# Kernel tuning notes

Hardware: AMD Instinct MI355X
Metric: run time of the kernel (lower is better)

Reference implementation:

```python
"""Hybrid streaming-encoder block (Hymba-style parallel head groups).

Each layer: sandwich RMSNorm around one mixer sub-layer. A single combined input
projection feeds two head groups that read the same normalised input:
  group A: stick-breaking attention (8 heads x 64, strictly causal, no positions)
  group B: mLSTM matrix memory (4 heads x 128, chunkwise-parallel, stabilised)
Each group has a SiLU gate path of its own width (Mamba-style widening); the
gated group outputs are concatenated and sent through one output projection,
post-normed and added to the residual. Then a per-layer input embedding p[i]
is projected to D_MODEL, gated by sigmoid(residual) and added.

Inputs:  x (BATCH, SEQ, D_MODEL), p (DEPTH, BATCH, SEQ, 256), per-layer weights.
Output:  (BATCH, SEQ, D_MODEL).
"""
import jax, jax.numpy as jnp
from jax import lax

D_MODEL = 1024
BATCH = 8
SEQ = 4096
DEPTH = 1

CHUNK = 64
SB_BLOCK = 128
PLE_DIM = 256
MIX_WIDTH = D_MODEL
SB_WIDTH = MIX_WIDTH // 2
ML_WIDTH = MIX_WIDTH - SB_WIDTH
SB_HEADS = 8
ML_HEADS = 4
CONV_K = 4
EPS = 1e-6
SPLIT_SIZES = (SB_WIDTH, SB_WIDTH, SB_WIDTH, SB_WIDTH, ML_WIDTH, ML_WIDTH, ML_WIDTH, ML_WIDTH, ML_WIDTH, ML_HEADS, ML_HEADS)
N_IN = 4 * SB_WIDTH + 5 * ML_WIDTH + 2 * ML_HEADS


def _rmsnorm(x, w):
    xf = x.astype(jnp.float32)
    y = xf * lax.rsqrt(jnp.mean(xf * xf, axis=-1, keepdims=True) + EPS)
    return (y * w.astype(jnp.float32)).astype(x.dtype)


def _head_rmsnorm(y, w, n_heads):
    b, s, width = y.shape
    yf = y.astype(jnp.float32).reshape(b, s, n_heads, width // n_heads)
    yf = yf * lax.rsqrt(jnp.mean(yf * yf, axis=-1, keepdims=True) + EPS)
    return (yf.reshape(b, s, width) * w.astype(jnp.float32)).astype(y.dtype)


def _split_cols(u):
    bounds = []
    acc = 0
    for size in SPLIT_SIZES[:-1]:
        acc += size
        bounds.append(acc)
    return jnp.split(u, bounds, axis=-1)


def _split_heads(u, n_heads):
    b, s, width = u.shape
    return u.reshape(b, s, n_heads, width // n_heads).transpose(0, 2, 1, 3)


def _merge_heads(u):
    b, h, s, d = u.shape
    return u.transpose(0, 2, 1, 3).reshape(b, s, h * d)


def _causal_conv(u, w, bias):
    s = u.shape[1]
    k = w.shape[0]
    up = jnp.pad(u, ((0, 0), (k - 1, 0), (0, 0)))
    out = bias
    for j in range(k):
        out = out + w[j] * up[:, j:j + s]
    return out


def _stick_breaking_attention(q, k, v):
    s = q.shape[2]
    d = q.shape[3]
    scale = d ** -0.5
    outs = []
    for blk in range(s // SB_BLOCK):
        q0 = blk * SB_BLOCK
        k_end = q0 + SB_BLOCK
        qb = q[:, :, q0:k_end]
        kb = k[:, :, :k_end]
        vb = v[:, :, :k_end]
        z = jnp.einsum('bhqd,bhkd->bhqk', qb, kb).astype(jnp.float32) * scale
        t_pos = q0 + jnp.arange(SB_BLOCK)[:, None]
        s_pos = jnp.arange(k_end)[None, :]
        strict = s_pos < t_pos
        log_beta = jax.nn.log_sigmoid(z)
        log_keep = jnp.where(strict, log_beta - z, 0.0)
        after = lax.cumsum(log_keep, axis=3, reverse=True) - log_keep
        a = jnp.where(strict, jnp.exp(log_beta + after), 0.0)
        outs.append(jnp.einsum('bhqk,bhkd->bhqd', a, vb.astype(jnp.float32)))
    return jnp.concatenate(outs, axis=2).astype(q.dtype)


def _mlstm_chunkwise(q, k, v, i_pre, f_pre):
    out_dtype = q.dtype
    f32 = jnp.float32
    bsz, nh, s, d = q.shape
    nc = s // CHUNK

    def chunks(t):
        return t.astype(f32).reshape(bsz, nh, nc, CHUNK, d)

    q = chunks(q)
    k = chunks(k) * (d ** -0.5)
    v = chunks(v)
    ig = i_pre.astype(f32).transpose(0, 2, 1).reshape(bsz, nh, nc, CHUNK)
    lf = jax.nn.log_sigmoid(f_pre.astype(f32)).transpose(0, 2, 1).reshape(bsz, nh, nc, CHUNK)
    b = jnp.cumsum(lf, axis=-1)
    b_last = b[..., -1]

    g = b_last[..., None] - b + ig
    m_loc = jnp.max(g, axis=-1)
    w_loc = jnp.exp(g - m_loc[..., None])
    c_loc = jnp.einsum('bhcs,bhcsv,bhcsd->bhcvd', w_loc, v, k)
    n_loc = jnp.einsum('bhcs,bhcsd->bhcd', w_loc, k)

    def step(carry, xs):
        c_st, n_st, m_st = carry
        bl, ml, cl, nl = xs
        m_new = jnp.maximum(bl + m_st, ml)
        a = jnp.exp(bl + m_st - m_new)
        gg = jnp.exp(ml - m_new)
        c_new = a[..., None, None] * c_st + gg[..., None, None] * cl
        n_new = a[..., None] * n_st + gg[..., None] * nl
        return (c_new, n_new, m_new), (c_st, n_st, m_st)

    init = (jnp.zeros((bsz, nh, d, d), f32), jnp.zeros((bsz, nh, d), f32), jnp.zeros((bsz, nh), f32))
    xs = (jnp.moveaxis(b_last, 2, 0), jnp.moveaxis(m_loc, 2, 0), jnp.moveaxis(c_loc, 2, 0), jnp.moveaxis(n_loc, 2, 0))
    _, (c_prev, n_prev, m_prev) = lax.scan(step, init, xs)
    c_prev = jnp.moveaxis(c_prev, 0, 2)
    n_prev = jnp.moveaxis(n_prev, 0, 2)
    m_prev = jnp.moveaxis(m_prev, 0, 2)

    causal = jnp.tril(jnp.ones((CHUNK, CHUNK), dtype=bool))
    d_log = jnp.where(causal, b[..., :, None] - b[..., None, :] + ig[..., None, :], -jnp.inf)
    m_t = jnp.maximum(b + m_prev[..., None], jnp.max(d_log, axis=-1))
    w_intra = jnp.exp(d_log - m_t[..., None])
    scores = jnp.einsum('bhcld,bhcsd->bhcls', q, k) * w_intra
    carry_scale = jnp.exp(b + m_prev[..., None] - m_t)
    num = jnp.einsum('bhcls,bhcsv->bhclv', scores, v) + carry_scale[..., None] * jnp.einsum('bhcld,bhcvd->bhclv', q, c_prev)
    den = jnp.sum(scores, axis=-1) + carry_scale * jnp.einsum('bhcld,bhcd->bhcl', q, n_prev)
    h = num / jnp.maximum(jnp.abs(den), jnp.exp(-m_t))[..., None]
    return h.reshape(bsz, nh, s, d).astype(out_dtype)


def setup_inputs(seed: int = 0) -> dict:
    key = jax.random.key(seed)
    ks = jax.random.split(key, 15)
    nrm = jax.random.normal
    f32 = jnp.float32
    return {
        'x': nrm(ks[0], (BATCH, SEQ, D_MODEL), f32),
        'p': nrm(ks[1], (DEPTH, BATCH, SEQ, PLE_DIM), f32),
        'pre_norm_w': 1.0 + 0.05 * nrm(ks[2], (DEPTH, D_MODEL), f32),
        'w_in': nrm(ks[3], (DEPTH, D_MODEL, N_IN), f32) * D_MODEL ** -0.5,
        'ml_conv_w': nrm(ks[4], (DEPTH, CONV_K, 2 * ML_WIDTH), f32) * CONV_K ** -0.5,
        'ml_conv_b': 0.02 * nrm(ks[5], (DEPTH, 2 * ML_WIDTH), f32),
        'ml_i_bias': 0.1 * nrm(ks[6], (DEPTH, ML_HEADS), f32),
        'ml_f_bias': jnp.linspace(3.0, 6.0, ML_HEADS, dtype=f32)[None, :] + 0.01 * nrm(ks[7], (DEPTH, ML_HEADS), f32),
        'sb_norm_w': 1.0 + 0.05 * nrm(ks[8], (DEPTH, SB_WIDTH), f32),
        'ml_norm_w': 1.0 + 0.05 * nrm(ks[9], (DEPTH, ML_WIDTH), f32),
        'w_out': nrm(ks[10], (DEPTH, MIX_WIDTH, D_MODEL), f32) * MIX_WIDTH ** -0.5,
        'post_norm_w': 1.0 + 0.05 * nrm(ks[11], (DEPTH, D_MODEL), f32),
        'ple_w_up': nrm(ks[12], (DEPTH, PLE_DIM, D_MODEL), f32) * PLE_DIM ** -0.5,
        'ple_w_gate': nrm(ks[13], (DEPTH, D_MODEL, D_MODEL), f32) * D_MODEL ** -0.5,
        'ple_b_gate': 0.02 * nrm(ks[14], (DEPTH, D_MODEL), f32),
    }


def reference(x, p, pre_norm_w, w_in, ml_conv_w, ml_conv_b, ml_i_bias, ml_f_bias, sb_norm_w, ml_norm_w, w_out, post_norm_w, ple_w_up, ple_w_gate, ple_b_gate):
    h = x
    for i in range(DEPTH):
        u = _rmsnorm(h, pre_norm_w[i])
        proj = u @ w_in[i]
        sb_q, sb_k, sb_v, sb_z, ml_q, ml_k, ml_v, ml_o, ml_z, ml_i, ml_f = _split_cols(proj)

        y_sb = _stick_breaking_attention(_split_heads(sb_q, SB_HEADS), _split_heads(sb_k, SB_HEADS), _split_heads(sb_v, SB_HEADS))
        y_sb = _head_rmsnorm(_merge_heads(y_sb), sb_norm_w[i], SB_HEADS) * jax.nn.silu(sb_z)

        qk = jax.nn.silu(_causal_conv(jnp.concatenate([ml_q, ml_k], axis=-1), ml_conv_w[i], ml_conv_b[i]))
        ml_q, ml_k = jnp.split(qk, 2, axis=-1)
        y_ml = _mlstm_chunkwise(_split_heads(ml_q, ML_HEADS), _split_heads(ml_k, ML_HEADS), _split_heads(ml_v, ML_HEADS), ml_i + ml_i_bias[i], ml_f + ml_f_bias[i])
        y_ml = jax.nn.sigmoid(ml_o) * _merge_heads(y_ml)
        y_ml = _head_rmsnorm(y_ml, ml_norm_w[i], ML_HEADS) * jax.nn.silu(ml_z)

        y = jnp.concatenate([y_sb, y_ml], axis=-1) @ w_out[i]
        h = h + _rmsnorm(y, post_norm_w[i])

        gate = jax.nn.sigmoid(h @ ple_w_gate[i] + ple_b_gate[i])
        h = h + gate * (p[i] @ ple_w_up[i])
    return h
```

## Files before the change

kernel.hip:

```cpp
#include <hip/hip_runtime.h>
#include <hip/hip_cooperative_groups.h>
#include <cstdio>
#include <cstdint>
namespace cg = cooperative_groups;

namespace pg8 {
#define PG8_LAS __attribute__((address_space(3)))
typedef unsigned short bf16_t;
typedef short bf16x8 __attribute__((ext_vector_type(8)));
typedef float f32x4 __attribute__((ext_vector_type(4)));
typedef unsigned u32x4 __attribute__((ext_vector_type(4)));
constexpr int BM = 256, BK = 64, HALF = 128, HTB = HALF * BK * 2  , STAGE_BYTES = 8 * HTB, NXCD = 8, WGM = 8;

__host__ __device__ __forceinline__ int lds_byte(int r, int c) { const int st = (r >> 4) * 2 + (c >> 5), rr = r & 15, cc = c & 31, ob = rr * 64 + cc * 2; return st * 1024 + (ob ^ (((ob >> 9) & 1) << 5)); }
__host__ __device__ __forceinline__ void stage_rc(int b, int& R, int& C) { const int st = b / 1024, sb = b % 1024, swz = sb ^ (((sb >> 9) & 1) << 5); R = (st >> 1) * 16 + swz / 64; C = (st & 1) * 32 + (swz % 64) / 2; }
__host__ __device__ __forceinline__ int perm32(int rho) { const int n = rho >> 4, i = rho & 15; return 8 * (i >> 2) + 4 * n + (i & 3); }

struct Unit { int pm, pn; };
struct Gemm { const bf16_t* A; const bf16_t* Bt; int M, N, K; };

struct StaticOrder {
    int nM, nN, nwg, G, c;
    __host__ __device__ void init(int M, int N, int G_, int c_) { nM = M / BM; nN = N / BM; nwg = nM * nN; G = G_; c = c_; }
    __host__ __device__ bool next(int i, Unit& u) const {
// ... 133 lines not shown
            PG8_WAIT_V(6); PG8_BAR; PG8_MMA(1, 1, At, B1); PG8_BAR;
            }
        }
        if constexpr (ALIGN_EPI) { if (wr == 0) PG8_BAR; }
        if constexpr (!Epi::AFTER_DRAIN) { E(acc, cur, wr, wc, fr, fq); S.done(cur); }
        if (!has_next) break;
#pragma unroll
        for (int a = 0; a < 2; ++a)
#pragma unroll
            for (int b = 0; b < 2; ++b)
#pragma unroll
                for (int m = 0; m < 4; ++m)
#pragma unroll
                    for (int n = 0; n < 2; ++n) acc[a][b][m][n] = (f32x4){0.f, 0.f, 0.f, 0.f};
        cur = nxt; cA = nA; cB = nB; ++ui;
        if constexpr (ALIGN_EPI) { if (wr == 1) PG8_BAR; }
    }
    PG8_WAIT_V(0);
    if constexpr (!ALIGN_EPI) { if (wr == 0) PG8_BAR; }
    PG8_BAR;
    if constexpr (Epi::AFTER_DRAIN) { E.fused(acc, cur, wr, wc, fr, fq, lds, wid, lane); S.done(cur); }
#undef PG8_SA
#undef PG8_SB
#undef PG8_STAGE
#undef PG8_LDA
#undef PG8_LDB
#undef PG8_MMA
#undef PG8_WAIT_V
#undef PG8_WAIT_L
#undef PG8_BAR
#undef PG8_SCHED
}
}
#define LAS __attribute__((address_space(3)))
typedef unsigned short bf16;
typedef unsigned v4u __attribute__((ext_vector_type(4)));
typedef unsigned v2u __attribute__((ext_vector_type(2)));
typedef float f32x4 __attribute__((ext_vector_type(4)));
typedef short bf16x8 __attribute__((ext_vector_type(8)));
typedef short s16x4 __attribute__((ext_vector_type(4)));
typedef float f32x16 __attribute__((ext_vector_type(16)));
constexpr int DM = 1024, NB = 8, SEQ = 4096, MTOK = NB * SEQ, NIN = 4616, NPROJ = 4608, PLE = 256;
constexpr int C_SBQ = 0, C_SBK = 512, C_SBV = 1024, C_SBZ = 1536, C_MLQ = 2048, C_MLK = 2560, C_MLV = 3072, C_MLO = 3584, C_MLZ = 4096;
constexpr float EPS = 1e-6f;
constexpr size_t MiB = 1u << 20;
constexpr size_t WS_WIN = 1 * MiB, WS_WOUT = 10 * MiB, WS_WGATE = 12 * MiB, WS_WUP = 14 * MiB, WS_GATES = 15 * MiB;
constexpr size_t WS_U = 16 * MiB;
constexpr size_t WS_PROJ = 80 * MiB;
constexpr size_t WS_PU = 368 * MiB, WS_PB = 432 * MiB, WS_QKC = 448 * MiB, WS_END = 512 * MiB;
constexpr int LDS_BYTES = 147456;

__device__ __forceinline__ unsigned f2bf(float f) { unsigned u = __builtin_bit_cast(unsigned, f); return (u + 0x7fffu + ((u >> 16) & 1u)) >> 16; }
__device__ __forceinline__ unsigned pk2(float lo, float hi) { return f2bf(lo) | (f2bf(hi) << 16); }
__device__ __forceinline__ float bflo(unsigned w) { return __builtin_bit_cast(float, w << 16); }
__device__ __forceinline__ float bfhi(unsigned w) { return __builtin_bit_cast(float, w & 0xffff0000u); }
__device__ __forceinline__ float bf1(bf16 v) { return __builtin_bit_cast(float, ((unsigned)v) << 16); }
__device__ __forceinline__ float wave_sum(float v) {
#pragma unroll
    for (int o = 1; o < 64; o <<= 1) v += __shfl_xor(v, o);
    return v;
}
__device__ __forceinline__ float sigmoidf_(float x) { return 1.f / (1.f + __expf(-x)); }
__device__ __forceinline__ float siluf_(float x) { return x / (1.f + __expf(-x)); }
#define LDS_WAIT() asm volatile("s_waitcnt lgkmcnt(0)" ::: "memory")

__device__ __forceinline__ void p0_transpose_item(const float* W, int K, int pitch, int nblk, bf16* WT, LAS float* scr, int item, int lane) {
    const int kb = item / nblk, nb = item % nblk, k0 = 64 * kb, n0 = 32 * nb;
#pragma unroll 8
    for (int i = 0; i < 32; ++i) { const int kk = 2 * i + (lane >> 5); scr[kk * 33 + (lane & 31)] = W[(size_t)(k0 + kk) * pitch + n0 + (lane & 31)]; }
    LDS_WAIT(); asm volatile("" ::: "memory");
    const int c = lane & 7;
#pragma unroll
    for (int j = 0; j < 4; ++j) { const int n = (lane >> 3) + 8 * j; const LAS float* s = scr + (8 * c) * 33 + n;
        v4u o; o.x = pk2(s[0 * 33], s[1 * 33]); o.y = pk2(s[2 * 33], s[3 * 33]); o.z = pk2(s[4 * 33], s[5 * 33]); o.w = pk2(s[6 * 33], s[7 * 33]);
        *(v4u*)(WT + (size_t)(n0 + n) * K + k0 + 8 * c) = o; }
    LDS_WAIT(); asm volatile("" ::: "memory");
}

struct EpiGate {
    static constexpr bool PERM = true, AFTER_DRAIN = false;
    float* out; const bf16* pu; const float* bias;
    __device__ __forceinline__ void operator()(const pg8::f32x4 (&acc)[2][2][4][2], const pg8::Unit& u, int wr, int wc, int fr, int fq) const {
        const int row0 = u.pm * 256 + wr * 64 + fr, col0 = u.pn * 256 + wc * 32 + 8 * fq;
#pragma unroll
        for (int ai = 0; ai < 2; ++ai)
#pragma unroll
            for (int m = 0; m < 4; ++m) { const size_t ro = (size_t)(row0 + ai * 128 + m * 16) * DM;
#pragma unroll
                for (int bj = 0; bj < 2; ++bj) { const int c = col0 + bj * 128;
                    const f32x4 b0 = *(const f32x4*)(bias + c), b1 = *(const f32x4*)(bias + c + 4);
                    const f32x4 h0 = *(const f32x4*)(out + ro + c), h1 = *(const f32x4*)(out + ro + c + 4);
                    const v4u pw = *(const v4u*)(pu + ro + c);
                    const f32x4 v0 = acc[ai][bj][m][0] + b0, v1 = acc[ai][bj][m][1] + b1;
                    f32x4 o0, o1;
                    o0[0] = h0[0] + sigmoidf_(v0[0]) * bflo(pw.x); o0[1] = h0[1] + sigmoidf_(v0[1]) * bfhi(pw.x);
                    o0[2] = h0[2] + sigmoidf_(v0[2]) * bflo(pw.y); o0[3] = h0[3] + sigmoidf_(v0[3]) * bfhi(pw.y);
                    o1[0] = h1[0] + sigmoidf_(v1[0]) * bflo(pw.z); o1[1] = h1[1] + sigmoidf_(v1[1]) * bfhi(pw.z);
                    o1[2] = h1[2] + sigmoidf_(v1[2]) * bflo(pw.w); o1[3] = h1[3] + sigmoidf_(v1[3]) * bfhi(pw.w);
                    *(f32x4*)(out + ro + c) = o0; *(f32x4*)(out + ro + c + 4) = o1; } }
    }
};

struct Args { const float* in[15]; float* out; unsigned char* ws; };
struct Ctx {
    LAS unsigned char* lds; int tid, lane, wave, gw, NGW;
    const float *x, *p, *pre_w, *w_in, *conv_w, *conv_b, *i_bias, *f_bias, *sb_w, *ml_w, *w_out, *post_w, *w_up, *w_gate, *b_gate;
    float* out; bf16 *WT_IN, *WT_OUT, *WT_GATE, *WT_UP, *U, *Y, *HB, *PROJ, *Y2, *PU, *PB, *QKC; float* GATES;
};

__device__ __forceinline__ void phase0(Ctx& F) {
    {
        LAS float* scr = (LAS float*)(F.lds + F.wave * 16384);
        constexpr int I_IN = 16 * 144, I_O = 16 * 32, I_G = 16 * 32, I_U = 4 * 32, NIT = I_IN + I_O + I_G + I_U;
        for (int it = F.gw; it < NIT; it += F.NGW) {
            int r = it;
            if (r < I_IN) { p0_transpose_item(F.w_in, DM, NIN, 144, F.WT_IN, scr, r, F.lane); continue; } r -= I_IN;
            if (r < I_O) { p0_transpose_item(F.w_out, DM, DM, 32, F.WT_OUT, scr, r, F.lane); continue; } r -= I_O;
            if (r < I_G) { p0_transpose_item(F.w_gate, DM, DM, 32, F.WT_GATE, scr, r, F.lane); continue; } r -= I_G;
            p0_transpose_item(F.w_up, PLE, DM, 32, F.WT_UP, scr, r, F.lane);
        }
    }
    __syncthreads();
    LAS float* Wg = (LAS float*)F.lds;
    for (int e = F.tid; e < 1024 * 8; e += 512) Wg[e] = F.w_in[(size_t)(e >> 3) * NIN + NPROJ + (e & 7)];
    __syncthreads();
    {
        f32x4 pw[4];
#pragma unroll
        for (int j = 0; j < 4; ++j) pw[j] = *((const f32x4*)F.pre_w + F.lane + 64 * j);
        f32x4 ib = *(const f32x4*)F.i_bias, fb = *(const f32x4*)F.f_bias;
        f32x4 vn[4];
        { const f32x4* xr = (const f32x4*)(F.x + (size_t)F.gw * DM) + F.lane;
#pragma unroll
          for (int j = 0; j < 4; ++j) vn[j] = xr[64 * j]; }
        for (int m = F.gw; m < MTOK; m += F.NGW) {
            f32x4 v[4];
#pragma unroll
            for (int j = 0; j < 4; ++j) v[j] = vn[j];
            if (m + F.NGW < MTOK) { const f32x4* xr = (const f32x4*)(F.x + (size_t)(m + F.NGW) * DM) + F.lane;
#pragma unroll
                for (int j = 0; j < 4; ++j) vn[j] = xr[64 * j]; }
            float s = 0.f;
#pragma unroll
            for (int j = 0; j < 4; ++j) s += (v[j].x * v[j].x + v[j].y * v[j].y) + (v[j].z * v[j].z + v[j].w * v[j].w);
            const float rstd = 1.0f / sqrtf(wave_sum(s) * (1.f / DM) + EPS);
            float g[8];
#pragma unroll
            for (int i = 0; i < 8; ++i) g[i] = 0.f;
            unsigned long long* o8 = (unsigned long long*)(F.U + (size_t)m * DM) + F.lane;
#pragma unroll
            for (int j = 0; j < 4; ++j) {
                const f32x4 u = v[j] * rstd * pw[j];
                o8[64 * j] = (unsigned long long)pk2(u.x, u.y) | ((unsigned long long)pk2(u.z, u.w) << 32);
#pragma unroll
                for (int e = 0; e < 4; ++e) { const LAS f32x4* wg = (const LAS f32x4*)(Wg + (256 * j + 4 * F.lane + e) * 8); const f32x4 a = wg[0], b = wg[1]; const float ue = u[e];
                    g[0] += ue * a.x; g[1] += ue * a.y; g[2] += ue * a.z; g[3] += ue * a.w; g[4] += ue * b.x; g[5] += ue * b.y; g[6] += ue * b.z; g[7] += ue * b.w; }
            }
#pragma unroll
            for (int i = 0; i < 8; ++i) g[i] = wave_sum(g[i]);
            if (F.lane == 0) {
                f32x4 gi, gf;
#pragma unroll
                for (int i = 0; i < 4; ++i) { gi[i] = g[i] + ib[i]; const float fp = g[4 + i] + fb[i];
                    gf[i] = fp >= 0.f ? -log1pf(expf(-fp)) : fp - log1pf(expf(fp)); }
                *(f32x4*)(F.GATES + (size_t)m * 8) = gi; *(f32x4*)(F.GATES + (size_t)m * 8 + 4) = gf;
            }
        }
    }
    for (size_t e = (size_t)(blockIdx.x * 512 + F.tid) * 8; e < (size_t)MTOK * PLE; e += (size_t)gridDim.x * 512 * 8) {
        const f32x4 a = *(const f32x4*)(F.p + e), b = *(const f32x4*)(F.p + e + 4);
        v4u o; o.x = pk2(a.x, a.y); o.y = pk2(a.z, a.w); o.z = pk2(b.x, b.y); o.w = pk2(b.z, b.w);
        *(v4u*)(F.PB + e) = o;
    }
}

__device__ __forceinline__ void phase_conv(Ctx& F) {
    const size_t NITEM = (size_t)MTOK * 128;
    for (size_t it = (size_t)blockIdx.x * 512 + F.tid; it < NITEM; it += (size_t)gridDim.x * 512) {
        const int row = (int)(it >> 7), c0 = (int)(it & 127) * 8, t = row & (SEQ - 1);
        float acc[8];
#pragma unroll
        for (int e = 0; e < 8; ++e) acc[e] = F.conv_b[c0 + e];
// ... 175 lines not shown
        for (int i = 0; i < 16; ++i) { o[0][i] = 0.f; o[1][i] = 0.f; }
        float R = 0.f;
        for (int it = kt; it >= 0; --it) {
            const int k0 = 64 * it;
            asm volatile("" ::: "memory");
#pragma unroll
            for (int i = 0; i < 8; ++i) *(LAS v4u*)(vt + (8 * i + (lane >> 3)) * VP + 16 * (lane & 7)) = vr[i];
            asm volatile("" ::: "memory");
            bf16x8 kc[2][4];
#pragma unroll
            for (int hh = 0; hh < 2; ++hh)
#pragma unroll
                for (int d0 = 0; d0 < 4; ++d0) kc[hh][d0] = kf[hh][d0];
            if (it > 0) LOAD_KV(kf, vr, k0 - 64);
            const bool first = (it == kt);
            const bool do_hi = !first || (k0 + 32 <= q0 + 30);
            f32x16 p0, p1;
#pragma unroll
            for (int i = 0; i < 16; ++i) { p0[i] = 0.f; p1[i] = 0.f; }
#pragma unroll
            for (int d0 = 0; d0 < 4; ++d0) p0 = __builtin_amdgcn_mfma_f32_32x32x16_bf16(kc[0][d0], qr[d0], p0, 0, 0, 0);
            if (do_hi) {
#pragma unroll
                for (int d0 = 0; d0 < 4; ++d0) p1 = __builtin_amdgcn_mfma_f32_32x32x16_bf16(kc[1][d0], qr[d0], p1, 0, 0, 0);
                if (first) sb_half<true>(p1, R, k0 + 32 + 4 * hi, t, hi); else sb_half<false>(p1, R, k0 + 32 + 4 * hi, t, hi);
            }
            const bool do_lo = !(do_hi && __all(R < -151.f));
            if (do_lo) { if (first) sb_half<true>(p0, R, k0 + 4 * hi, t, hi); else sb_half<false>(p0, R, k0 + 4 * hi, t, hi); }
#pragma unroll
            for (int hh = 1; hh >= 0; --hh) {
                if (hh == 1 && !do_hi) continue;
                if (hh == 0 && !do_lo) continue;
#pragma unroll
                for (int s = 0; s < 2; ++s) {
                    const bf16x8 pa = pack8(hh ? p1 : p0, s);
#pragma unroll
                    for (int dh = 0; dh < 2; ++dh) {
                        const LAS unsigned char* vb = vt + troff + (32 * hh + 16 * s) * VP + 64 * dh;
                        const s16x4 lo = vtr(vb), hi4 = vtr(vb + 8 * VP);
                        const bf16x8 vf = {lo[0], lo[1], lo[2], lo[3], hi4[0], hi4[1], hi4[2], hi4[3]};
                        o[dh] = __builtin_amdgcn_mfma_f32_32x32x16_bf16(pa, vf, o[dh], 0, 0, 0);
                    }
                }
            }
            if (!do_lo || __all(R < -151.f)) break;
        }
#undef LOAD_KV
        asm volatile("" ::: "memory");
        LAS float* os = (LAS float*)vt;
#pragma unroll
        for (int dh = 0; dh < 2; ++dh)
#pragma unroll
            for (int i = 0; i < 16; ++i) os[((i & 3) + 8 * (i >> 2) + 4 * hi) * 65 + 32 * dh + r32] = o[dh][i];
        asm volatile("" ::: "memory");
        const int q = lane >> 1, hf = lane & 1;
        float ov[32]; float ss = 0.f;
#pragma unroll
        for (int e = 0; e < 32; ++e) { ov[e] = os[q * 65 + 32 * hf + e]; ss += ov[e] * ov[e]; }
        ss += __shfl_xor(ss, 1);
        const float rstd = 1.0f / sqrtf(ss * (1.f / 64.f) + EPS);
        const size_t row = (size_t)b * SEQ + q0 + q;
        const int c0 = h * 64 + 32 * hf;
#pragma unroll
        for (int c = 0; c < 4; ++c) {
            const v4u zr = *(const v4u*)(F.PROJ + row * NPROJ + C_SBZ + c0 + 8 * c);
            const f32x4 w0 = *(const f32x4*)(F.sb_w + c0 + 8 * c), w1 = *(const f32x4*)(F.sb_w + c0 + 8 * c + 4);
            v4u w;
            w.x = pk2(ov[8 * c + 0] * rstd * w0.x * siluf_(bflo(zr.x)), ov[8 * c + 1] * rstd * w0.y * siluf_(bfhi(zr.x)));
            w.y = pk2(ov[8 * c + 2] * rstd * w0.z * siluf_(bflo(zr.y)), ov[8 * c + 3] * rstd * w0.w * siluf_(bfhi(zr.y)));
            w.z = pk2(ov[8 * c + 4] * rstd * w1.x * siluf_(bflo(zr.z)), ov[8 * c + 5] * rstd * w1.y * siluf_(bfhi(zr.z)));
            w.w = pk2(ov[8 * c + 6] * rstd * w1.z * siluf_(bflo(zr.w)), ov[8 * c + 7] * rstd * w1.w * siluf_(bfhi(zr.w)));
            *(v4u*)(F.Y + row * DM + c0 + 8 * c) = w;
        }
        asm volatile("" ::: "memory");
    }
}
constexpr int SL_N = 16384, SL_SC = 16512, SL_STRIDE = 16640;
__device__ __forceinline__ v4u scale8(v4u r, float s) {
    v4u o; o.x = cvtpk(bflo(r.x) * s, bfhi(r.x) * s); o.y = cvtpk(bflo(r.y) * s, bfhi(r.y) * s); o.z = cvtpk(bflo(r.z) * s, bfhi(r.z) * s); o.w = cvtpk(bflo(r.w) * s, bfhi(r.w) * s); return o;
}
template <int PASS> __device__ __forceinline__ void mlstm_fast(Ctx& F, float* SLOC) {
    constexpr int PT = 272, SP = 144, HP = 129;
    constexpr int L_Q = 0, L_K = 17408, L_V = 34816, L_VW = 52224, L_S = 69632, L_H = 78848, L_SC = 111872;
    LAS unsigned char* L = F.lds;
    LAS float* su = (LAS float*)(L + L_SC); LAS float* sM = su + 64; LAS float* sb = su + 128; LAS bf16* swb = (LAS bf16*)(su + 192);
    LAS float* Hs = (LAS float*)(L + L_H);
    int tid_ = F.tid; asm volatile("" : "+v"(tid_));
    const int tid = tid_, lane = tid & 63, w = __builtin_amdgcn_readfirstlane(tid >> 6), fr = lane & 15, fq = lane >> 4, tq = fr >> 2, tp = fr & 3;
    const int srow = tid >> 3, sc8 = tid & 7, v0 = 16 * w;
    const int nunits = PASS == 1 ? NB * 4 * 7 : NB * 4 * 8;
    for (int unit = blockIdx.x; unit < nunits; unit += gridDim.x) {
        int bh, seg; if (PASS == 1) { bh = unit / 7; seg = unit % 7; } else { bh = unit >> 3; seg = unit & 7; }
        const int b = bh >> 2, h = bh & 3;
        const size_t row0 = (size_t)b * SEQ + (size_t)seg * 512;
        f32x4 X[8], Xn[8];
#pragma unroll
        for (int t = 0; t < 8; ++t) { X[t] = (f32x4){0.f, 0.f, 0.f, 0.f}; Xn[t] = (f32x4){0.f, 0.f, 0.f, 0.f}; }
        float m_prev = PASS == 1 ? -1e30f : 0.f, bsum = 0.f;
        if (PASS == 2) {
            for (int j = 0; j < seg; ++j) {
                const float* S = SLOC + (size_t)(bh * 7 + j) * SL_STRIDE;
                const float mloc = S[SL_SC], Bs = S[SL_SC + 1];
                const float m_new = fmaxf(Bs + m_prev, mloc), fa = __expf(Bs + m_prev - m_new), fg = __expf(mloc - m_new);
#pragma unroll
                for (int t = 0; t < 8; ++t) { const f32x4 cl = *(const f32x4*)(S + (size_t)(t * 512 + tid) * 4); X[t] = X[t] * fa + cl * fg;
                    const f32x4 nl = *(const f32x4*)(S + SL_N + 16 * t + 4 * fq); Xn[t] = Xn[t] * fa + nl * fg; }
                m_prev = m_new;
            }
        }
        v4u pq0, pq1, pk0, pk1, pv0, pv1; float pig, plf;
#define MPREF(c_) do { const size_t rg_ = row0 + (size_t)(c_) * 64 + srow; \
            const bf16* qk_ = F.QKC + rg_ * 1024 + h * 128 + 8 * sc8; const bf16* vv_ = F.PROJ + rg_ * NPROJ + C_MLV + h * 128 + 8 * sc8; \
            if (PASS == 2) { pq0 = *(const v4u*)(qk_); pq1 = *(const v4u*)(qk_ + 64); } \
            pk0 = *(const v4u*)(qk_ + 512); pk1 = *(const v4u*)(qk_ + 512 + 64); pv0 = *(const v4u*)(vv_); pv1 = *(const v4u*)(vv_ + 64); \
            const float* gg_ = F.GATES + (row0 + (size_t)(c_) * 64 + lane) * 8; pig = gg_[h]; plf = gg_[4 + h]; } while (0)
        MPREF(0);
        for (int c = 0; c < 8; ++c) {
            const size_t rowc = row0 + (size_t)c * 64;
            __syncthreads();
            float bc = plf;
#pragma unroll
            for (int o = 1; o < 64; o <<= 1) { const float t_ = __shfl_up(bc, o); if (lane >= o) bc += t_; }
            const float u = pig - bc; float pm = u;
#pragma unroll
            for (int o = 1; o < 64; o <<= 1) { const float t_ = __shfl_up(pm, o); if (lane >= o) pm = fmaxf(pm, t_); }
            const float Mv = fmaxf(m_prev, pm), M63 = __shfl(Mv, 63), blast = __shfl(bc, 63);
            const float wgt = __expf(u - M63);
            if (w == 0) { su[lane] = u; sM[lane] = Mv; sb[lane] = bc; swb[lane] = (bf16)(cvtpk(wgt, 0.f) & 0xffffu); }
            const float wrow = __shfl(wgt, srow);
            *(LAS v4u*)(L + L_K + srow * PT + 16 * sc8) = pk0; *(LAS v4u*)(L + L_K + srow * PT + 16 * (sc8 + 8)) = pk1;
            *(LAS v4u*)(L + L_VW + srow * PT + 16 * sc8) = scale8(pv0, wrow); *(LAS v4u*)(L + L_VW + srow * PT + 16 * (sc8 + 8)) = scale8(pv1, wrow);
            if (PASS == 2) {
                *(LAS v4u*)(L + L_Q + srow * PT + 16 * sc8) = pq0; *(LAS v4u*)(L + L_Q + srow * PT + 16 * (sc8 + 8)) = pq1;
                *(LAS v4u*)(L + L_V + srow * PT + 16 * sc8) = pv0; *(LAS v4u*)(L + L_V + srow * PT + 16 * (sc8 + 8)) = pv1;
            }
            if (c + 1 < 8) MPREF(c + 1);
            __syncthreads();
            if (PASS == 2) {
                const int lt = w & 3, sp = w >> 2;
#pragma unroll
                for (int si = 0; si < 2; ++si) {
                    const int st = 2 * sp + si;
                    f32x4 acc = (f32x4){0.f, 0.f, 0.f, 0.f};
                    if (st <= lt) {
#pragma unroll
                        for (int ks = 0; ks < 4; ++ks) {
                            const bf16x8 ak = *(const LAS bf16x8*)(L + L_K + (16 * st + fr) * PT + (32 * ks + 8 * fq) * 2);
                            const bf16x8 bq = *(const LAS bf16x8*)(L + L_Q + (16 * lt + fr) * PT + (32 * ks + 8 * fq) * 2);
                            acc = __builtin_amdgcn_mfma_f32_16x16x32_bf16(ak, bq, acc, 0, 0, 0);
                        }
                        const f32x4 us = *(const LAS f32x4*)(su + 16 * st + 4 * fq); const float Ml = sM[16 * lt + fr];
                        const int l = 16 * lt + fr, s0 = 16 * st + 4 * fq;
#pragma unroll
                        for (int j = 0; j < 4; ++j) acc[j] = (s0 + j <= l) ? acc[j] * __expf(us[j] - Ml) : 0.f;
                    }
                    v2u pw; pw.x = cvtpk(acc[0], acc[1]); pw.y = cvtpk(acc[2], acc[3]);
                    *(LAS v2u*)(L + L_S + (16 * lt + fr) * SP + (16 * st + 4 * fq) * 2) = pw;
                }
                __syncthreads();
                f32x4 num[4], den[4];
#pragma unroll
                for (int i = 0; i < 4; ++i) { num[i] = (f32x4){0.f, 0.f, 0.f, 0.f}; den[i] = (f32x4){0.f, 0.f, 0.f, 0.f}; }
#pragma unroll
                for (int kk = 0; kk < 4; ++kk) {
                    v4u bsw, bnw;
                    bsw.x = cvtpk(X[2 * kk][0], X[2 * kk][1]); bsw.y = cvtpk(X[2 * kk][2], X[2 * kk][3]); bsw.z = cvtpk(X[2 * kk + 1][0], X[2 * kk + 1][1]); bsw.w = cvtpk(X[2 * kk + 1][2], X[2 * kk + 1][3]);
                    bnw.x = cvtpk(Xn[2 * kk][0], Xn[2 * kk][1]); bnw.y = cvtpk(Xn[2 * kk][2], Xn[2 * kk][3]); bnw.z = cvtpk(Xn[2 * kk + 1][0], Xn[2 * kk + 1][1]); bnw.w = cvtpk(Xn[2 * kk + 1][2], Xn[2 * kk + 1][3]);
                    const bf16x8 bs = __builtin_bit_cast(bf16x8, bsw), bn = __builtin_bit_cast(bf16x8, bnw);
#pragma unroll
                    for (int i = 0; i < 4; ++i) {
                        const LAS unsigned char* qa = L + L_Q + (16 * i + fr) * PT + (32 * kk + 4 * fq) * 2;
                        const v2u lo = *(const LAS v2u*)qa, hi = *(const LAS v2u*)(qa + 32);
                        const v4u aw = {lo.x, lo.y, hi.x, hi.y}; const bf16x8 aq = __builtin_bit_cast(bf16x8, aw);
                        num[i] = __builtin_amdgcn_mfma_f32_16x16x32_bf16(aq, bs, num[i], 0, 0, 0);
                        den[i] = __builtin_amdgcn_mfma_f32_16x16x32_bf16(aq, bn, den[i], 0, 0, 0);
                    }
                    __builtin_amdgcn_sched_barrier(0);
                }
#pragma unroll
                for (int i = 0; i < 4; ++i) { const f32x4 Ml = *(const LAS f32x4*)(sM + 16 * i + 4 * fq);
#pragma unroll
                    for (int j = 0; j < 4; ++j) { const float cs = __expf(m_prev - Ml[j]); num[i][j] *= cs; den[i][j] *= cs; } }
                const v4u onesw = {0x3f803f80u, 0x3f803f80u, 0x3f803f80u, 0x3f803f80u}; const bf16x8 ones = __builtin_bit_cast(bf16x8, onesw);
#pragma unroll
                for (int ks = 0; ks < 2; ++ks) {
                    const LAS unsigned char* vb = L + L_V + (32 * ks + 8 * fq + tq) * PT + (v0 + 4 * tp) * 2;
                    const s16x4 lo = vtr(vb), hi4 = vtr(vb + 4 * PT);
                    const bf16x8 bv = {lo[0], lo[1], lo[2], lo[3], hi4[0], hi4[1], hi4[2], hi4[3]};
#pragma unroll
                    for (int i = 0; i < 4; ++i) {
                        if (32 * ks > 16 * i + 15) continue;
                        const bf16x8 as = *(const LAS bf16x8*)(L + L_S + (16 * i + fr) * SP + (32 * ks + 8 * fq) * 2);
                        num[i] = __builtin_amdgcn_mfma_f32_16x16x32_bf16(as, bv, num[i], 0, 0, 0);
                        den[i] = __builtin_amdgcn_mfma_f32_16x16x32_bf16(as, ones, den[i], 0, 0, 0);
                    }
                }
#pragma unroll
                for (int i = 0; i < 4; ++i) { const f32x4 Ml = *(const LAS f32x4*)(sM + 16 * i + 4 * fq), bl = *(const LAS f32x4*)(sb + 16 * i + 4 * fq);
#pragma unroll
                    for (int j = 0; j < 4; ++j) Hs[(16 * i + 4 * fq + j) * HP + v0 + fr] = num[i][j] / fmaxf(fabsf(den[i][j]), __expf(-(bl[j] + Ml[j]))); }
            }
            {
                const float a = __expf(m_prev - M63);
#pragma unroll
                for (int t = 0; t < 8; ++t) { X[t] *= a; Xn[t] *= a; }
#pragma unroll
                for (int ks = 0; ks < 2; ++ks) {
                    const LAS unsigned char* vb = L + L_VW + (32 * ks + 8 * fq + tq) * PT + (v0 + 4 * tp) * 2;
                    const s16x4 lo = vtr(vb), hi4 = vtr(vb + 4 * PT);
                    const bf16x8 bv = {lo[0], lo[1], lo[2], lo[3], hi4[0], hi4[1], hi4[2], hi4[3]};
                    const bf16x8 bw = *(const LAS bf16x8*)(swb + 32 * ks + 8 * fq);
#pragma unroll
                    for (int t = 0; t < 8; ++t) {
                        const LAS unsigned char* kb = L + L_K + (32 * ks + 8 * fq + tq) * PT + (16 * t + 4 * tp) * 2;
                        const s16x4 klo = vtr(kb), khi = vtr(kb + 4 * PT);
                        const bf16x8 ak = {klo[0], klo[1], klo[2], klo[3], khi[0], khi[1], khi[2], khi[3]};
                        X[t] = __builtin_amdgcn_mfma_f32_16x16x32_bf16(ak, bv, X[t], 0, 0, 0);
                        Xn[t] = __builtin_amdgcn_mfma_f32_16x16x32_bf16(ak, bw, Xn[t], 0, 0, 0);
                        if (t & 1) __builtin_amdgcn_sched_barrier(0);
                    }
                }
                m_prev = blast + M63; bsum += blast;
            }
            if (PASS == 2) {
                v4u po0, po1, pz0, pz1;
                { const bf16* oz = F.PROJ + (rowc + srow) * NPROJ + h * 128 + 16 * sc8;
                  po0 = *(const v4u*)(oz + C_MLO); po1 = *(const v4u*)(oz + C_MLO + 8); pz0 = *(const v4u*)(oz + C_MLZ); pz1 = *(const v4u*)(oz + C_MLZ + 8); }
                __syncthreads();
                const unsigned ow[8] = {po0.x, po0.y, po0.z, po0.w, po1.x, po1.y, po1.z, po1.w}, zw[8] = {pz0.x, pz0.y, pz0.z, pz0.w, pz1.x, pz1.y, pz1.z, pz1.w};
                float yv[16]; float ss = 0.f;
#pragma unroll
                for (int e = 0; e < 8; ++e) { const float h0 = Hs[srow * HP + 16 * sc8 + 2 * e], h1 = Hs[srow * HP + 16 * sc8 + 2 * e + 1];
                    yv[2 * e] = sigmoidf_(bflo(ow[e])) * h0; yv[2 * e + 1] = sigmoidf_(bfhi(ow[e])) * h1; ss += yv[2 * e] * yv[2 * e] + yv[2 * e + 1] * yv[2 * e + 1]; }
                ss += __shfl_xor(ss, 1); ss += __shfl_xor(ss, 2); ss += __shfl_xor(ss, 4);
                const float rstd = 1.0f / sqrtf(ss * (1.f / 128.f) + EPS);
                const float* nw = F.ml_w + h * 128 + 16 * sc8;
                unsigned outw[8];
#pragma unroll
                for (int e = 0; e < 8; ++e) outw[e] = pk2(yv[2 * e] * rstd * nw[2 * e] * siluf_(bflo(zw[e])), yv[2 * e + 1] * rstd * nw[2 * e + 1] * siluf_(bfhi(zw[e])));
                bf16* yp = F.Y + (rowc + srow) * DM + 512 + h * 128 + 16 * sc8;
                *(v4u*)yp = (v4u){outw[0], outw[1], outw[2], outw[3]}; *(v4u*)(yp + 8) = (v4u){outw[4], outw[5], outw[6], outw[7]};
            }
        }
#undef MPREF
        if (PASS == 1) {
            float* S = SLOC + (size_t)(bh * 7 + seg) * SL_STRIDE;
#pragma unroll
            for (int t = 0; t < 8; ++t) { *(f32x4*)(S + (size_t)(t * 512 + tid) * 4) = X[t]; if (w == 0 && fr == 0) *(f32x4*)(S + SL_N + 16 * t + 4 * fq) = Xn[t]; }
            if (tid == 0) { S[SL_SC] = m_prev; S[SL_SC + 1] = bsum; }
        }
        __syncthreads();
    }
}
#define MIXERS(F) do { attn_fast(F, nullptr); mlstm_fast<1>(F, (float*)(args.ws + WS_PB)); GRID_SEAM(); mlstm_fast<2>(F, (float*)(args.ws + WS_PB)); } while (0)
#define GRID_SEAM() xcd_barrier(xbar)
#define GRID_SEAM_() xcd_barrier(xbar)
#ifndef REP_SYNC
#define REP_SYNC 0
#endif
#ifndef REP_P0
#define REP_P0 1
#endif
#ifndef REP_P1
#define REP_P1 1
#endif
#ifndef REP_P3
#define REP_P3 1
#endif
__global__ void __launch_bounds__(512, 2) fwd_kernel(Args args) {
    extern __shared__ __attribute__((aligned(16))) unsigned char lds_raw[];
    cg::grid_group grid = cg::this_grid();
    Ctx F;
    F.lds = (LAS unsigned char*)lds_raw;
    F.tid = threadIdx.x; F.lane = F.tid & 63; F.wave = __builtin_amdgcn_readfirstlane(F.tid >> 6);
    F.gw = blockIdx.x * 8 + F.wave; F.NGW = gridDim.x * 8;
    F.x = args.in[0]; F.p = args.in[1]; F.pre_w = args.in[2]; F.w_in = args.in[3]; F.conv_w = args.in[4]; F.conv_b = args.in[5]; F.i_bias = args.in[6]; F.f_bias = args.in[7];
    F.sb_w = args.in[8]; F.ml_w = args.in[9]; F.w_out = args.in[10]; F.post_w = args.in[11]; F.w_up = args.in[12]; F.w_gate = args.in[13]; F.b_gate = args.in[14];
    F.out = args.out; unsigned char* ws = args.ws;
    F.WT_IN = (bf16*)(ws + WS_WIN); F.WT_OUT = (bf16*)(ws + WS_WOUT); F.WT_GATE = (bf16*)(ws + WS_WGATE); F.WT_UP = (bf16*)(ws + WS_WUP); F.GATES = (float*)(ws + WS_GATES);
    F.U = (bf16*)(ws + WS_U); F.Y = F.U; F.HB = F.U; F.PROJ = (bf16*)(ws + WS_PROJ); F.Y2 = F.PROJ; F.PU = (bf16*)(ws + WS_PU); F.PB = (bf16*)(ws + WS_PB); F.QKC = (bf16*)(ws + WS_QKC);

    volatile LAS unsigned* bar_st = (volatile LAS unsigned*)(F.lds + 131072 + 512);
    if (F.tid < 2) bar_st[F.tid] = 0u;
    __syncthreads();
    unsigned* bar_words = (unsigned*)args.ws;
    if (args.ws == nullptr) grid.sync();
    const XcdBarrier xbar = xcd_barrier_post(bar_words, bar_st);
    for (int rep_ = 0; rep_ < REP_P0; ++rep_) phase0(F);
    GRID_SEAM_();

    for (int rep_ = 0; rep_ < REP_SYNC; ++rep_) GRID_SEAM();
    for (int rep_ = 0; rep_ < REP_P1; ++rep_) {
        pg8::Gemm g{F.U, F.WT_IN, MTOK, NPROJ, DM}; pg8::StaticOrder S; S.init(MTOK, NPROJ, gridDim.x, blockIdx.x);
        pg8::EpiBf16<0> E{F.PROJ, NPROJ, nullptr, 512, 512, 0.125f * 1.4426950408889634f};
        pg8::gemm_phase<pg8::EpiBf16<0>, pg8::StaticOrder, true, true>(F.lds, g, S, E);
        pg8::Gemm g2{F.PB, F.WT_UP, MTOK, DM, PLE}; pg8::StaticOrder S2; S2.init(MTOK, DM, gridDim.x, blockIdx.x);
        pg8::EpiBf16<0> E2{F.PU, DM, nullptr, 0, 0, 1.f};
        pg8::gemm_phase<pg8::EpiBf16<0>, pg8::StaticOrder, true, true>(F.lds, g2, S2, E2);
    }
    GRID_SEAM();
    for (int rep_ = 0; rep_ < REP_P0; ++rep_) phase_conv(F);
    GRID_SEAM();
    MIXERS(F);
    GRID_SEAM();
    for (int rep_ = 0; rep_ < REP_P3; ++rep_) {
        pg8::Gemm g{F.Y, F.WT_OUT, MTOK, DM, DM}; pg8::StaticOrder S; S.init(MTOK, DM, gridDim.x, blockIdx.x);
        pg8::EpiBf16<0> E{F.Y2, DM, nullptr, 0, 0, 1.f};
        pg8::gemm_phase<pg8::EpiBf16<0>, pg8::StaticOrder, true, true>(F.lds, g, S, E);
    }
    GRID_SEAM();
    for (int rep_ = 0; rep_ < REP_P0; ++rep_) phase_norm(F);
    GRID_SEAM();
    {
        pg8::Gemm g{F.HB, F.WT_GATE, MTOK, DM, DM}; pg8::StaticOrder S; S.init(MTOK, DM, gridDim.x, blockIdx.x);
        EpiGate E{F.out, F.PU, F.b_gate};
        pg8::gemm_phase<EpiGate, pg8::StaticOrder, true, true>(F.lds, g, S, E);
    }
}

extern "C" void kernel_launch(void* const* d_in, const int* in_sizes, int n_in, void* d_out, int out_size, void* d_ws, size_t ws_size, hipStream_t stream) {
    static int grid = 0;
    if (grid == 0) {
        if (n_in != 15 || out_size != MTOK * DM || ws_size < WS_END) { fprintf(stderr, "kernel_launch: unexpected shapes (n_in %d out %d ws %zu)\n", n_in, out_size, ws_size); grid = -1; return; }
        int dev = 0, cus = 0, per_cu = 0;
        (void)hipGetDevice(&dev); (void)hipDeviceGetAttribute(&cus, hipDeviceAttributeMultiprocessorCount, dev);
        if (hipFuncSetAttribute((const void*)fwd_kernel, hipFuncAttributeMaxDynamicSharedMemorySize, LDS_BYTES) != hipSuccess) { fprintf(stderr, "kernel_launch: hipFuncSetAttribute failed\n"); grid = -1; return; }
        if (hipOccupancyMaxActiveBlocksPerMultiprocessor(&per_cu, (const void*)fwd_kernel, 512, LDS_BYTES) != hipSuccess || per_cu < 1) { fprintf(stderr, "kernel_launch: occupancy query says %d\n", per_cu); per_cu = 1; }
        (void)hipGetLastError();
        grid = cus * 1;
        if (grid <= 0) grid = 256;
    }
    if (grid < 0) return;
    Args a{};
    for (int i = 0; i < 15; ++i) a.in[i] = (const float*)d_in[i];
    a.out = (float*)d_out; a.ws = (unsigned char*)d_ws;
    if (hipMemsetAsync(d_ws, 0, 32768, stream) != hipSuccess) { fprintf(stderr, "kernel_launch: memset of the control words failed\n"); return; }
    void* kargs[] = {&a};
    hipError_t e = hipLaunchCooperativeKernel((const void*)fwd_kernel, dim3(grid), dim3(512), kargs, LDS_BYTES, stream);
    if (e != hipSuccess) fprintf(stderr, "kernel_launch: cooperative launch failed: %s (grid %d)\n", hipGetErrorString(e), grid);
}
```

Baseline: 972.8 us.

## Fuse mLSTM causal conv into chunk loader and drop separate conv phase

The standalone causal depthwise conv phase and its grid barrier are removed. The mLSTM chunk loop now loads raw q/k projections into LDS, applies the 4-tap conv, SiLU and key scaling in place, and carries a 3-row halo between chunks. Next-chunk prefetch is moved later in the loop, and the gate-GEMM epilogue hoists bias loads and batches its residual and PLE loads two rows at a time. This saves one grid sync and a global round trip for the convolved q/k buffer, at the cost of extra LDS traffic, an added block barrier per chunk, and redundant conv work across the PASS 1 and PASS 2 units.

```diff
diff --git a/kernel.hip b/kernel.hip
--- a/kernel.hip
+++ b/kernel.hip
@@ -239,22 +239,32 @@
     float* out; const bf16* pu; const float* bias;
     __device__ __forceinline__ void operator()(const pg8::f32x4 (&acc)[2][2][4][2], const pg8::Unit& u, int wr, int wc, int fr, int fq) const {
         const int row0 = u.pm * 256 + wr * 64 + fr, col0 = u.pn * 256 + wc * 32 + 8 * fq;
+        f32x4 bv[2][2];
+#pragma unroll
+        for (int bj = 0; bj < 2; ++bj) { bv[bj][0] = *(const f32x4*)(bias + col0 + bj * 128); bv[bj][1] = *(const f32x4*)(bias + col0 + bj * 128 + 4); }
 #pragma unroll
         for (int ai = 0; ai < 2; ++ai)
 #pragma unroll
-            for (int m = 0; m < 4; ++m) { const size_t ro = (size_t)(row0 + ai * 128 + m * 16) * DM;
-#pragma unroll
-                for (int bj = 0; bj < 2; ++bj) { const int c = col0 + bj * 128;
-                    const f32x4 b0 = *(const f32x4*)(bias + c), b1 = *(const f32x4*)(bias + c + 4);
-                    const f32x4 h0 = *(const f32x4*)(out + ro + c), h1 = *(const f32x4*)(out + ro + c + 4);
-                    const v4u pw = *(const v4u*)(pu + ro + c);
-                    const f32x4 v0 = acc[ai][bj][m][0] + b0, v1 = acc[ai][bj][m][1] + b1;
-                    f32x4 o0, o1;
-                    o0[0] = h0[0] + sigmoidf_(v0[0]) * bflo(pw.x); o0[1] = h0[1] + sigmoidf_(v0[1]) * bfhi(pw.x);
-                    o0[2] = h0[2] + sigmoidf_(v0[2]) * bflo(pw.y); o0[3] = h0[3] + sigmoidf_(v0[3]) * bfhi(pw.y);
-                    o1[0] = h1[0] + sigmoidf_(v1[0]) * bflo(pw.z); o1[1] = h1[1] + sigmoidf_(v1[1]) * bfhi(pw.z);
-                    o1[2] = h1[2] + sigmoidf_(v1[2]) * bflo(pw.w); o1[3] = h1[3] + sigmoidf_(v1[3]) * bfhi(pw.w);
-                    *(f32x4*)(out + ro + c) = o0; *(f32x4*)(out + ro + c + 4) = o1; } }
+            for (int mp = 0; mp < 2; ++mp) {
+                f32x4 hh[2][2][2]; v4u pw[2][2];
+#pragma unroll
+                for (int mm = 0; mm < 2; ++mm) { const size_t ro = (size_t)(row0 + ai * 128 + (2 * mp + mm) * 16) * DM;
+#pragma unroll
+                    for (int bj = 0; bj < 2; ++bj) { const int c = col0 + bj * 128;
+                        hh[mm][bj][0] = *(const f32x4*)(out + ro + c); hh[mm][bj][1] = *(const f32x4*)(out + ro + c + 4); pw[mm][bj] = *(const v4u*)(pu + ro + c); } }
+#pragma unroll
+                for (int mm = 0; mm < 2; ++mm) { const int m = 2 * mp + mm; const size_t ro = (size_t)(row0 + ai * 128 + m * 16) * DM;
+#pragma unroll
+                    for (int bj = 0; bj < 2; ++bj) { const int c = col0 + bj * 128;
+                        const f32x4 v0 = acc[ai][bj][m][0] + bv[bj][0], v1 = acc[ai][bj][m][1] + bv[bj][1];
+                        const f32x4 h0 = hh[mm][bj][0], h1 = hh[mm][bj][1]; const v4u q = pw[mm][bj];
+                        f32x4 o0, o1;
+                        o0[0] = h0[0] + sigmoidf_(v0[0]) * bflo(q.x); o0[1] = h0[1] + sigmoidf_(v0[1]) * bfhi(q.x);
+                        o0[2] = h0[2] + sigmoidf_(v0[2]) * bflo(q.y); o0[3] = h0[3] + sigmoidf_(v0[3]) * bfhi(q.y);
+                        o1[0] = h1[0] + sigmoidf_(v1[0]) * bflo(q.z); o1[1] = h1[1] + sigmoidf_(v1[1]) * bfhi(q.z);
+                        o1[2] = h1[2] + sigmoidf_(v1[2]) * bflo(q.w); o1[3] = h1[3] + sigmoidf_(v1[3]) * bfhi(q.w);
+                        *(f32x4*)(out + ro + c) = o0; *(f32x4*)(out + ro + c + 4) = o1; } }
+            }
     }
 };
 
@@ -596,14 +606,17 @@
 template <int PASS> __device__ __forceinline__ void mlstm_fast(Ctx& F, float* SLOC) {
     constexpr int PT = 272, SP = 144, HP = 129;
     constexpr int L_Q = 0, L_K = 17408, L_V = 34816, L_VW = 52224, L_S = 69632, L_H = 78848, L_SC = 111872;
+    constexpr int L_RAWQ = L_S, L_RAWK = L_S + 17408;
+    constexpr int L_HALO = L_SC + 1024, L_CW = L_HALO + 3072;
+    static_assert(L_RAWK + 17408 <= L_SC && L_CW + 5120 <= 131072, "mLSTM LDS map");
     LAS unsigned char* L = F.lds;
     LAS float* su = (LAS float*)(L + L_SC); LAS float* sM = su + 64; LAS float* sb = su + 128; LAS bf16* swb = (LAS bf16*)(su + 192);
     LAS float* Hs = (LAS float*)(L + L_H);
-    int tid_ = F.tid; asm volatile("" : "+v"(tid_));
-    const int tid = tid_, lane = tid & 63, w = __builtin_amdgcn_readfirstlane(tid >> 6), fr = lane & 15, fq = lane >> 4, tq = fr >> 2, tp = fr & 3;
-    const int srow = tid >> 3, sc8 = tid & 7, v0 = 16 * w;
     const int nunits = PASS == 1 ? NB * 4 * 7 : NB * 4 * 8;
     for (int unit = blockIdx.x; unit < nunits; unit += gridDim.x) {
+        int tid_ = F.tid; asm volatile("" : "+v"(tid_));
+        const int tid = tid_, lane = tid & 63, w = __builtin_amdgcn_readfirstlane(tid >> 6), fr = lane & 15, fq = lane >> 4, tq = fr >> 2, tp = fr & 3;
+        const int srow = tid >> 3, sc8 = tid & 7, v0 = 16 * w;
         int bh, seg; if (PASS == 1) { bh = unit / 7; seg = unit % 7; } else { bh = unit >> 3; seg = unit & 7; }
         const int b = bh >> 2, h = bh & 3;
         const size_t row0 = (size_t)b * SEQ + (size_t)seg * 512;
@@ -622,9 +635,19 @@
                 m_prev = m_new;
             }
         }
+        __syncthreads();
+        { int tu = tid; asm volatile("" : "+v"(tu));
+          LAS float* cw = (LAS float*)(L + L_CW);
+          for (int e = tu; e < 1280; e += 512) { float val;
+              if (e < 1024) { const int tn = e >> 9, j = (e >> 7) & 3, cch = e & 127; val = F.conv_w[j * 1024 + tn * 512 + h * 128 + cch]; }
+              else { const int tn = (e - 1024) >> 7, cch = e & 127; val = F.conv_b[tn * 512 + h * 128 + cch]; }
+              cw[e] = val; }
+          if (tu < 96) { const int tn = tu >= 48 ? 1 : 0, r = (tu - 48 * tn) >> 4, c16 = tu & 15; v4u hv = (v4u){0u, 0u, 0u, 0u};
+              if (seg > 0) hv = *(const v4u*)(F.PROJ + (row0 - 3 + r) * NPROJ + (tn ? C_MLK : C_MLQ) + h * 128 + 8 * c16);
+              *(LAS v4u*)(L + L_HALO + (tn * 3 + r) * 256 + 16 * c16) = hv; } }
         v4u pq0, pq1, pk0, pk1, pv0, pv1; float pig, plf;
 #define MPREF(c_) do { const size_t rg_ = row0 + (size_t)(c_) * 64 + srow; \
-            const bf16* qk_ = F.QKC + rg_ * 1024 + h * 128 + 8 * sc8; const bf16* vv_ = F.PROJ + rg_ * NPROJ + C_MLV + h * 128 + 8 * sc8; \
+            const bf16* qk_ = F.PROJ + rg_ * NPROJ + C_MLQ + h * 128 + 8 * sc8; const bf16* vv_ = F.PROJ + rg_ * NPROJ + C_MLV + h * 128 + 8 * sc8; \
             if (PASS == 2) { pq0 = *(const v4u*)(qk_); pq1 = *(const v4u*)(qk_ + 64); } \
             pk0 = *(const v4u*)(qk_ + 512); pk1 = *(const v4u*)(qk_ + 512 + 64); pv0 = *(const v4u*)(vv_); pv1 = *(const v4u*)(vv_ + 64); \
             const float* gg_ = F.GATES + (row0 + (size_t)(c_) * 64 + lane) * 8; pig = gg_[h]; plf = gg_[4 + h]; } while (0)
@@ -642,13 +665,43 @@
             const float wgt = __expf(u - M63);
             if (w == 0) { su[lane] = u; sM[lane] = Mv; sb[lane] = bc; swb[lane] = (bf16)(cvtpk(wgt, 0.f) & 0xffffu); }
             const float wrow = __shfl(wgt, srow);
-            *(LAS v4u*)(L + L_K + srow * PT + 16 * sc8) = pk0; *(LAS v4u*)(L + L_K + srow * PT + 16 * (sc8 + 8)) = pk1;
+            *(LAS v4u*)(L + L_RAWK + srow * PT + 16 * sc8) = pk0; *(LAS v4u*)(L + L_RAWK + srow * PT + 16 * (sc8 + 8)) = pk1;
             *(LAS v4u*)(L + L_VW + srow * PT + 16 * sc8) = scale8(pv0, wrow); *(LAS v4u*)(L + L_VW + srow * PT + 16 * (sc8 + 8)) = scale8(pv1, wrow);
             if (PASS == 2) {
-                *(LAS v4u*)(L + L_Q + srow * PT + 16 * sc8) = pq0; *(LAS v4u*)(L + L_Q + srow * PT + 16 * (sc8 + 8)) = pq1;
+                *(LAS v4u*)(L + L_RAWQ + srow * PT + 16 * sc8) = pq0; *(LAS v4u*)(L + L_RAWQ + srow * PT + 16 * (sc8 + 8)) = pq1;
                 *(LAS v4u*)(L + L_V + srow * PT + 16 * sc8) = pv0; *(LAS v4u*)(L + L_V + srow * PT + 16 * (sc8 + 8)) = pv1;
             }
-            if (c + 1 < 8) MPREF(c + 1);
+            __syncthreads();
+            { const int cgp = tid & 31, tn = cgp >> 4, c16 = cgp & 15, rg4 = tid >> 5;
+              if (PASS == 2 || tn == 1) {
+                  const LAS unsigned char* rawb = L + (tn ? L_RAWK : L_RAWQ) + 16 * c16;
+                  const LAS unsigned char* halob = L + L_HALO + ((c & 1) * 6 + tn * 3) * 256 + 16 * c16;
+#pragma unroll 1
+                  for (int hf = 0; hf < 2; ++hf) {
+                      v2u rw[7];
+#pragma unroll
+                      for (int i = 0; i < 7; ++i) { const int rr = 4 * rg4 - 3 + i; rw[i] = *(const LAS v2u*)((rr >= 0 ? rawb + rr * PT : halob + (3 + rr) * 256) + 8 * hf); }
+                      const LAS float* cw = (const LAS float*)(L + L_CW) + tn * 512 + 8 * c16 + 4 * hf;
+                      const f32x4 b0 = *(const LAS f32x4*)((const LAS float*)(L + L_CW) + 1024 + tn * 128 + 8 * c16 + 4 * hf);
+                      f32x4 w0[4];
+#pragma unroll
+                      for (int j = 0; j < 4; ++j) w0[j] = *(const LAS f32x4*)(cw + j * 128);
+                      const float sc = tn ? 0.08838834764831845f : 1.0f;
+#pragma unroll
+                      for (int o = 0; o < 4; ++o) {
+                          f32x4 a0 = b0;
+#pragma unroll
+                          for (int j = 0; j < 4; ++j) { const v2u r = rw[o + j];
+                              a0[0] += w0[j][0] * bflo(r.x); a0[1] += w0[j][1] * bfhi(r.x); a0[2] += w0[j][2] * bflo(r.y); a0[3] += w0[j][3] * bfhi(r.y); }
+                          v2u ov; ov.x = cvtpk(siluf_(a0[0]) * sc, siluf_(a0[1]) * sc); ov.y = cvtpk(siluf_(a0[2]) * sc, siluf_(a0[3]) * sc);
+                          *(LAS v2u*)(L + (tn ? L_K : L_Q) + (4 * rg4 + o) * PT + 16 * c16 + 8 * hf) = ov;
+                      }
+                      if (rg4 == 15) {
+#pragma unroll
+                          for (int r = 0; r < 3; ++r) *(LAS v2u*)(L + L_HALO + (((c + 1) & 1) * 6 + tn * 3 + r) * 256 + 16 * c16 + 8 * hf) = rw[4 + r];
+                      }
+                  }
+              } }
             __syncthreads();
             if (PASS == 2) {
                 const int lt = w & 3, sp = w >> 2;
@@ -714,6 +767,7 @@
 #pragma unroll
                     for (int j = 0; j < 4; ++j) Hs[(16 * i + 4 * fq + j) * HP + v0 + fr] = num[i][j] / fmaxf(fabsf(den[i][j]), __expf(-(bl[j] + Ml[j]))); }
             }
+            if (c + 1 < 8) MPREF(c + 1);
             {
                 const float a = __expf(m_prev - M63);
 #pragma unroll
@@ -813,8 +867,6 @@
         pg8::gemm_phase<pg8::EpiBf16<0>, pg8::StaticOrder, true, true>(F.lds, g2, S2, E2);
     }
     GRID_SEAM();
-    for (int rep_ = 0; rep_ < REP_P0; ++rep_) phase_conv(F);
-    GRID_SEAM();
     MIXERS(F);
     GRID_SEAM();
     for (int rep_ = 0; rep_ < REP_P3; ++rep_) {
```

New measurement: 906.6 us. 1.07x faster.
